# Performance work log

Hardware: AMD Instinct MI355X
Metric: run time of the kernel (lower is better)

The kernel has to match this reference:

```python
import math
import jax
import jax.numpy as jnp
from jax import lax
import numpy as np

D_MODEL = 1024
BATCH = 8
SEQ = 2048
DEPTH = 2

MEM_LEN = 256
ROPE_THETA = 500000.0
ROPE_FRAC = 4
LN_EPS = 1e-5
NEG_INF = -1e30
DEEPNORM_ALPHA = (2 * DEPTH) ** 0.25
DEEPNORM_BETA = (8 * DEPTH) ** -0.25

A_HEADS = 4
A_QK_DIM = D_MODEL // 32
A_V_DIM = 2 * A_QK_DIM
A_QBLK = 128
B_HEADS = 6
B_HEAD_DIM = D_MODEL // 16
B_GROUPS = ((128, 1), (512, 4), (2048, 16))
C_HEADS = 4
C_K_DIM = 3 * D_MODEL // 64
C_V_DIM = 3 * D_MODEL // 32
C_GATE_RANK = 16
C_GATE_TAU = 16.0
C_CHUNK = 16

IN_SPLITS = (
    A_HEADS * 2 * A_QK_DIM, A_HEADS * 2 * A_QK_DIM, A_HEADS * A_V_DIM,
    B_HEADS * B_HEAD_DIM, B_HEADS * B_HEAD_DIM, B_HEADS * B_HEAD_DIM,
    C_HEADS * C_K_DIM, C_HEADS * C_K_DIM, C_HEADS * C_V_DIM, C_HEADS * C_V_DIM,
    C_GATE_RANK,
)
IN_BOUNDS = tuple(int(c) for c in np.cumsum((0,) + IN_SPLITS))
IN_COLS = IN_BOUNDS[-1]
VALUE_SLOTS = (2, 5, 8)

XA_HEADS = 4
XA_HEAD_DIM = D_MODEL // XA_HEADS
F_DENSE = ((8 * D_MODEL // 3 + 127) // 128) * 128
N_EXPERTS = 8
TOP_K = 2
F_MOE = 7 * D_MODEL // 2
N_DENSE = (DEPTH + 1) // 2
N_MOE = DEPTH // 2


def layer_norm(x, g, b):
    xf = x.astype(jnp.float32)
    mu = xf.mean(-1, keepdims=True)
    var = jnp.square(xf - mu).mean(-1, keepdims=True)
    return ((xf - mu) * lax.rsqrt(var + LN_EPS) * g + b).astype(x.dtype)


def rms_norm(x, g):
    xf = x.astype(jnp.float32)
    return (xf * lax.rsqrt(jnp.mean(xf * xf, -1, keepdims=True) + LN_EPS) * g).astype(x.dtype)


def apply_partial_rope(x, positions):
    rot = x.shape[-1] // ROPE_FRAC
    inv_freq = ROPE_THETA ** (-jnp.arange(0, rot, 2, dtype=jnp.float32) / rot)
    ang = positions.astype(jnp.float32)[..., None] * inv_freq
    bshape = ang.shape[:2] + (1,) * (x.ndim - 3) + ang.shape[-1:]
    cos = jnp.cos(ang).reshape(bshape).astype(x.dtype)
    sin = jnp.sin(ang).reshape(bshape).astype(x.dtype)
    x1, x2, xp = x[..., :rot // 2], x[..., rot // 2:rot], x[..., rot:]
    return jnp.concatenate([x1 * cos - x2 * sin, x2 * cos + x1 * sin, xp], axis=-1)


def diff_attention(q, k, v, lam, lam_init, norm_g):
    bsz, seq, heads, _, dqk = q.shape
    nqb = seq // A_QBLK
    scale = dqk ** -0.5
    q_blocks = q.reshape(bsz, nqb, A_QBLK, heads, 2, dqk).transpose(1, 0, 2, 3, 4, 5)
    starts = jnp.arange(nqb, dtype=jnp.int32) * A_QBLK
    kpos = jnp.arange(seq, dtype=jnp.int32)

    def one_block(args):
        qb, start = args
        s = jnp.einsum('bqhmd,bkhmd->bhmqk', qb, k, preferred_element_type=jnp.float32) * scale
        qpos = start + jnp.arange(A_QBLK, dtype=jnp.int32)
        causal = kpos[None, :] <= qpos[:, None]
        p = jax.nn.softmax(jnp.where(causal, s, NEG_INF), axis=-1)
        a = p[:, :, 0] - lam * p[:, :, 1]
        return jnp.einsum('bhqk,bkhd->bqhd', a.astype(v.dtype), v)

    o = lax.map(one_block, (q_blocks, starts))
    o = o.transpose(1, 0, 2, 3, 4).reshape(bsz, seq, heads, v.shape[-1])
    return rms_norm(o, norm_g) * (1.0 - lam_init)


def dilated_group(q, k, v, window, dilation):
    bsz, seq, heads, dh = q.shape
    span = window // dilation
    sub_len = seq // dilation
    nb = -(-sub_len // span)
    pad = nb * span - sub_len

    def to_blocks(t):
        t = t.reshape(bsz, sub_len, dilation, heads, dh).transpose(0, 2, 3, 1, 4)
        t = jnp.pad(t, ((0, 0), (0, 0), (0, 0), (0, pad), (0, 0)))
        return t.reshape(bsz, dilation, heads, nb, span, dh)

    def with_prev(t):
        prev = jnp.pad(t, ((0, 0), (0, 0), (0, 0), (1, 0), (0, 0), (0, 0)))[:, :, :, :-1]
        return jnp.concatenate([prev, t], axis=4)

    qb = to_blocks(q)
    kk = with_prev(to_blocks(k))
    vv = with_prev(to_blocks(v))
    s = jnp.einsum('brhnqd,brhnkd->brhnqk', qb, kk, preferred_element_type=jnp.float32) * dh ** -0.5
    qi = jnp.arange(span)[:, None]
    ki = jnp.arange(2 * span)[None, :]
    dist = qi + span - ki
    band = (dist >= 0) & (dist <= span)
    has_prev = (jnp.arange(nb) > 0)[:, None, None] | (ki >= span)[None]
    valid = band[None] & has_prev
    s = jnp.where(valid, s, NEG_INF)
    m = s.max(-1, keepdims=True)
    p = jnp.exp(s - m)
    l = p.sum(-1, keepdims=True)
    o = jnp.einsum('brhnqk,brhnkd->brhnqd', (p / l).astype(v.dtype), vv)
    lse = (m + jnp.log(l))[..., 0]

    def from_blocks(t):
        t = t.reshape((bsz, dilation, heads, nb * span) + t.shape[5:])[:, :, :, :sub_len]
        t = jnp.moveaxis(t, 3, 1)
        return t.reshape((bsz, seq, heads) + t.shape[4:])

    return from_blocks(o), from_blocks(lse)


def dilated_attention(q, k, v):
    outs, lses = zip(*[dilated_group(q, k, v, w, r) for (w, r) in B_GROUPS])
    wts = jax.nn.softmax(jnp.stack(lses, axis=0), axis=0)
    return jnp.einsum('gbsh,gbshd->bshd', wts.astype(q.dtype), jnp.stack(outs, axis=0))


def gla_chunked(q, k, v, log_a):
    bsz, seq, heads, dk = q.shape
    dv = v.shape[-1]
    n = seq // C_CHUNK

    def to_chunks(t):
        return t.astype(jnp.float32).reshape(bsz, n, C_CHUNK, heads, t.shape[-1]).transpose(0, 3, 1, 2, 4)

    q, k, v, log_a = map(to_chunks, (q, k, v, log_a))
    q = q * dk ** -0.5
    b = jnp.cumsum(log_a, axis=3)
    causal = jnp.tril(jnp.ones((C_CHUNK, C_CHUNK), dtype=bool))
    diff = b[:, :, :, :, None, :] - b[:, :, :, None, :, :]
    decay = jnp.exp(jnp.where(causal[:, :, None], diff, NEG_INF))
    scores = jnp.einsum('bhnid,bhnjd,bhnijd->bhnij', q, k, decay)
    o_intra = jnp.einsum('bhnij,bhnjv->bhniv', scores, v)
    b_last = b[:, :, :, -1]
    u = jnp.einsum('bhncd,bhncv->bhndv', k * jnp.exp(b_last[:, :, :, None] - b), v)

    def step(state, inp):
        g, u_n = inp
        return jnp.exp(g)[..., None] * state + u_n, state

    init = jnp.zeros((bsz, heads, dk, dv), jnp.float32)
    _, s_prev = lax.scan(step, init, (jnp.moveaxis(b_last, 2, 0), jnp.moveaxis(u, 2, 0)))
    s_prev = jnp.moveaxis(s_prev, 0, 2)
    o_inter = jnp.einsum('bhncd,bhndv->bhncv', q * jnp.exp(b), s_prev)
    return (o_intra + o_inter).transpose(0, 2, 3, 1, 4).reshape(bsz, seq, heads, dv)


def hybrid_mixer(x, positions, w_in, lam_q1, lam_k1, lam_q2, lam_k2, lam_init,
                 diff_g, gla_wa2, gla_ba, gla_g, w_out):
    bsz, seq, _ = x.shape
    h = x @ w_in
    qa, ka, va, qb, kb, vb, qc, kc, vc, gc, rc = jnp.split(h, IN_BOUNDS[1:-1], axis=-1)
    qa = apply_partial_rope(qa.reshape(bsz, seq, A_HEADS, 2, A_QK_DIM), positions)
    ka = apply_partial_rope(ka.reshape(bsz, seq, A_HEADS, 2, A_QK_DIM), positions)
    va = va.reshape(bsz, seq, A_HEADS, A_V_DIM)
    f32 = jnp.float32
    lam = (jnp.exp(jnp.sum(lam_q1.astype(f32) * lam_k1.astype(f32)))
           - jnp.exp(jnp.sum(lam_q2.astype(f32) * lam_k2.astype(f32))) + lam_init)
    oa = diff_attention(qa, ka, va, lam, lam_init, diff_g)
    qb = apply_partial_rope(qb.reshape(bsz, seq, B_HEADS, B_HEAD_DIM), positions)
    kb = apply_partial_rope(kb.reshape(bsz, seq, B_HEADS, B_HEAD_DIM), positions)
    vb = vb.reshape(bsz, seq, B_HEADS, B_HEAD_DIM)
    ob = dilated_attention(qb, kb, vb)
    log_a = jax.nn.log_sigmoid((rc @ gla_wa2 + gla_ba).astype(f32)) / C_GATE_TAU
    oc = gla_chunked(qc.reshape(bsz, seq, C_HEADS, C_K_DIM), kc.reshape(bsz, seq, C_HEADS, C_K_DIM),
                     vc.reshape(bsz, seq, C_HEADS, C_V_DIM), log_a.reshape(bsz, seq, C_HEADS, C_K_DIM))
    oc = rms_norm(oc, gla_g).astype(x.dtype) * jax.nn.silu(gc.reshape(bsz, seq, C_HEADS, C_V_DIM))
    o = jnp.concatenate([oa.reshape(bsz, seq, -1), ob.reshape(bsz, seq, -1),
                         oc.reshape(bsz, seq, -1)], axis=-1)
    return o @ w_out


def memory_cross_attention(x, mem, wq, wkv, wo):
    bsz, seq, _ = x.shape
    q = (x @ wq).reshape(bsz, seq, XA_HEADS, XA_HEAD_DIM)
    k, v = jnp.split(mem @ wkv, 2, axis=-1)
    k = k.reshape(bsz, mem.shape[1], XA_HEADS, XA_HEAD_DIM)
    v = v.reshape(bsz, mem.shape[1], XA_HEADS, XA_HEAD_DIM)
    s = jnp.einsum('bqhd,bkhd->bhqk', q, k, preferred_element_type=jnp.float32) * XA_HEAD_DIM ** -0.5
    p = jax.nn.softmax(s, axis=-1)
    o = jnp.einsum('bhqk,bkhd->bqhd', p.astype(v.dtype), v).reshape(bsz, seq, D_MODEL)
    return o @ wo


def swiglu(x, w13, w2):
    gate, up = jnp.split(x @ w13, 2, axis=-1)
    return (jax.nn.silu(gate) * up) @ w2


def moe_swiglu(x, router, w13, w2):
    logits = (x @ router).astype(jnp.float32)
    top_vals, top_idx = lax.top_k(logits, TOP_K)
    top_w = jax.nn.softmax(top_vals, axis=-1)
    gates = jnp.einsum('bsk,bske->bse', top_w, jax.nn.one_hot(top_idx, N_EXPERTS, dtype=jnp.float32))
    out = jnp.zeros_like(x)
    for e in range(N_EXPERTS):
        out = out + gates[..., e:e + 1].astype(x.dtype) * swiglu(x, w13[e], w2[e])
    return out


def setup_inputs(seed: int = 0) -> dict:
    key = jax.random.key(seed)
    ks = jax.random.split(key, 28)

    def nrm(k, shape, scale):
        return jax.random.normal(k, shape, jnp.float32) * scale

    def gain(k, shape):
        return 1.0 + 0.02 * jax.random.normal(k, shape, jnp.float32)

    def bias(k, shape):
        return 0.02 * jax.random.normal(k, shape, jnp.float32)

    col_scale = np.ones((IN_COLS,), np.float32)
    for slot in VALUE_SLOTS:
        col_scale[IN_BOUNDS[slot]:IN_BOUNDS[slot + 1]] = DEEPNORM_BETA
    offset = jax.random.randint(ks[2], (BATCH, 1), 0, 4096, dtype=jnp.int32)
    positions = (offset + jnp.arange(SEQ, dtype=jnp.int32)[None, :]).astype(jnp.int32)
    ds = D_MODEL ** -0.5
    return {
        'x': nrm(ks[0], (BATCH, SEQ, D_MODEL), 1.0),
        'mem': nrm(ks[1], (BATCH, MEM_LEN, D_MODEL), 1.0),
        'positions': positions,
        'w_in': nrm(ks[3], (DEPTH, D_MODEL, IN_COLS), ds) * jnp.asarray(col_scale),
        'lam_q1': nrm(ks[4], (DEPTH, A_QK_DIM), 0.1),
        'lam_k1': nrm(ks[5], (DEPTH, A_QK_DIM), 0.1),
# ... rest of the reference not shown
```

## Files before the change

### kernel.hip

```cpp
#include <hip/hip_runtime.h>
#include <hip/hip_cooperative_groups.h>
#include <cstdio>
#include <cmath>
#include <cstring>
namespace cg = cooperative_groups;

#define DI __device__ __forceinline__
typedef unsigned short u16;
typedef __attribute__((ext_vector_type(8))) short bf16x8;
typedef __attribute__((ext_vector_type(4))) short s16x4;
typedef __attribute__((ext_vector_type(16))) float f32x16;
typedef __attribute__((ext_vector_type(2))) float f32x2;
typedef __attribute__((ext_vector_type(2))) __bf16 bf16x2_t;
typedef __attribute__((ext_vector_type(4))) unsigned u32x4;
typedef __attribute__((ext_vector_type(2))) unsigned u32x2;
#define PH_IDS const int tid = ltid(); const int lane = tid & 63, w = tid >> 6; const int gwave = blockIdx.x * 4 + w; (void)lane; (void)gwave; \
  char* ws = lws(p); char* u = ws + OFF_UNION; u16* xbf = (u16*)(ws + OFF_XBF); float* xf = (float*)(ws + OFF_XF); float* y = (float*)(ws + OFF_Y); int* ctr = (int*)(ws + OFF_CTR); float* lnstats = (float*)(ws + OFF_STATS); (void)lnstats; (void)u; (void)xbf; (void)xf; (void)y; (void)ctr;
#ifndef PROBE_PHASE
#define PROBE_PHASE -1
#endif
#define REP(k) ((PROBE_PHASE == (k)) ? 2 : 1)
#define MFMA32(a, b, c) __builtin_amdgcn_mfma_f32_32x32x16_bf16((a), (b), (c), 0, 0, 0)

constexpr int NTHR = 256;
// ... 442 lines not shown
  }
};

struct EpiMoe2 {
  u16* mo; const int* list; const float* gl; int cnt;
  DI void operator()(f32x16 (&acc)[2][2], int mbase, int nbase, int lane) const {
    const int l32 = lane & 31, hh = lane >> 5;
#pragma unroll
    for (int mt = 0; mt < 2; ++mt)
#pragma unroll
      for (int i = 0; i < 16; ++i) {
        const int r = mbase + mt * 32 + crow(i, hh);
        if (r < cnt) {
          const int tk = list[r]; const float gw = gl[r];
#pragma unroll
          for (int nt = 0; nt < 2; ++nt) mo[(size_t)tk * 1024 + nbase + nt * 32 + l32] = f2bf(gw * acc[mt][nt][i]);
        }
      }
  }
};

DI int dst_row(int n, int mode, int N) {
  if (mode == 0) return n;
  const int F = N >> 1;
  return n < F ? ((n >> 5) * 64 + (n & 31)) : (((n - F) >> 5) * 64 + 32 + ((n - F) & 31));
}
constexpr int TR_TILES = 2 * 2080 + 1408 + 704 + 8 * 1792 + 8 * 896;
DI void get_job(const Params& p, int t, Job& jb, int& lt) {
  char* ws = lws(p);
  if (t < 4160) {
    const int l = t / 2080, r = t % 2080;
    if (r < 800) { jb.src = p.w_in + (size_t)l * 1024 * 3088; jb.dst = (u16*)(ws + OFF_WT_IN) + (size_t)l * INP * 1024; jb.K = 1024; jb.N = 3088; jb.Npad = INP; jb.mode = 0; lt = r; }
    else if (r < 1056) { jb.src = p.w_out + (size_t)l * 1024 * 1024; jb.dst = (u16*)(ws + OFF_WT_OUT) + (size_t)l * 1024 * 1024; jb.K = 1024; jb.N = 1024; jb.Npad = 1024; jb.mode = 0; lt = r - 800; }
    else if (r < 1312) { jb.src = p.xa_wq + (size_t)l * 1024 * 1024; jb.dst = (u16*)(ws + OFF_WT_Q) + (size_t)l * 1024 * 1024; jb.K = 1024; jb.N = 1024; jb.Npad = 1024; jb.mode = 0; lt = r - 1056; }
    else if (r < 1824) { jb.src = p.xa_wkv + (size_t)l * 1024 * 2048; jb.dst = (u16*)(ws + OFF_WT_KV) + (size_t)l * 2048 * 1024; jb.K = 1024; jb.N = 2048; jb.Npad = 2048; jb.mode = 0; lt = r - 1312; }
    else { jb.src = p.xa_wo + (size_t)l * 1024 * 1024; jb.dst = (u16*)(ws + OFF_WT_O) + (size_t)l * 1024 * 1024; jb.K = 1024; jb.N = 1024; jb.Npad = 1024; jb.mode = 0; lt = r - 1824; }
  } else if (t < 5568) { jb.src = p.ffd_w13; jb.dst = (u16*)(ws + OFF_WT_F13); jb.K = 1024; jb.N = 2 * FD; jb.Npad = 2 * FD; jb.mode = 1; lt = t - 4160; }
  else if (t < 6272) { jb.src = p.ffd_w2; jb.dst = (u16*)(ws + OFF_WT_F2); jb.K = FD; jb.N = 1024; jb.Npad = 1024; jb.mode = 0; lt = t - 5568; }
  else if (t < 20608) { const int e = (t - 6272) / 1792; jb.src = p.moe_w13 + (size_t)e * 1024 * 2 * FM; jb.dst = (u16*)(ws + OFF_WT_M13) + (size_t)e * 2 * FM * 1024; jb.K = 1024; jb.N = 2 * FM; jb.Npad = 2 * FM; jb.mode = 1; lt = (t - 6272) % 1792; }
  else { const int e = (t - 20608) / 896; jb.src = p.moe_w2 + (size_t)e * FM * 1024; jb.dst = (u16*)(ws + OFF_WT_M2) + (size_t)e * 1024 * FM; jb.K = FM; jb.N = 1024; jb.Npad = 1024; jb.mode = 0; lt = (t - 20608) % 896; }
}
DI void tr_load(const Job& jb, int lt, float (&v)[16]) {
  const int tid = ltid(); const int tn = jb.Npad >> 6; const int tk = lt / tn, tnn = lt % tn; const int k0 = tk * 64, n0 = tnn * 64;
  const int j = tid & 63;
#pragma unroll
  for (int i = 0; i < 16; ++i) {
    const int k = i * 4 + (tid >> 6);
    v[i] = (n0 + j < jb.N) ? jb.src[(size_t)(k0 + k) * jb.N + n0 + j] : 0.f;
  }
}
DI void tr_store(const Job& jb, int lt, const float (&v)[16], float* ts) {
  const int tid = ltid(); const int tn = jb.Npad >> 6; const int tk = lt / tn, tnn = lt % tn; const int k0 = tk * 64, n0 = tnn * 64;
  const int j = tid & 63;
#pragma unroll
  for (int i = 0; i < 16; ++i) ts[(i * 4 + (tid >> 6)) * 65 + j] = v[i];
  __syncthreads();
  const int nr = tid >> 2; const int drow = (n0 + nr < jb.N) ? dst_row(n0 + nr, jb.mode, jb.N) : (n0 + nr);
#pragma unroll
  for (int cc = 0; cc < 2; ++cc) {
    const int c = (tid & 3) + 4 * cc; const float* t0 = ts + (c * 8) * 65 + nr;
    u32x4 u = {pack2(t0[0], t0[65]), pack2(t0[130], t0[195]), pack2(t0[260], t0[325]), pack2(t0[390], t0[455])};
    *(u32x4*)(jb.dst + (size_t)drow * jb.K + k0 + c * 8) = u;
  }
  __syncthreads();
}
DI void sincos_acc(float ang, float& c, float& s) {
  const double x = (double)ang;
  const double n = rint(x * 0.63661977236758134308);
  double r = fma(-n, 1.57079632679489655800e+00, x);
  r = fma(-n, 6.12323399573676603587e-17, r);
  const double r2 = r * r;
  double sp = -7.6471637318198164759e-13; sp = fma(sp, r2, 1.6059043836821614599e-10); sp = fma(sp, r2, -2.5052108385441718775e-8);
  sp = fma(sp, r2, 2.7557319223985890653e-6); sp = fma(sp, r2, -1.9841269841269841270e-4); sp = fma(sp, r2, 8.3333333333333333333e-3);
  sp = fma(sp, r2, -1.6666666666666666667e-1); const double sv = fma(sp * r2, r, r);
  double cp = 4.7794773323873852974e-14; cp = fma(cp, r2, -1.1470745597729724714e-11); cp = fma(cp, r2, 2.0876756987868098979e-9);
  cp = fma(cp, r2, -2.7557319223985890653e-7); cp = fma(cp, r2, 2.4801587301587301587e-5); cp = fma(cp, r2, -1.3888888888888888889e-3);
  cp = fma(cp, r2, 4.1666666666666666667e-2); cp = fma(cp, r2, -0.5); const double cv = fma(cp, r2, 1.0);
  const int q = ((int)n) & 3;
  const double so = (q == 0) ? sv : (q == 1) ? cv : (q == 2) ? -sv : -cv;
  const double co = (q == 0) ? cv : (q == 1) ? -sv : (q == 2) ? -cv : sv;
  c = (float)co; s = (float)so;
}

DI void softmax_tile(f32x16& S, float sc, float& mrun, float& lrun, float& corr, bf16x8& p0, bf16x8& p1) {
  float tmax = S[0];
#pragma unroll
  for (int i = 1; i < 16; ++i) tmax = fmaxf(tmax, S[i]);
  tmax = fmaxf(tmax, __shfl_xor(tmax, 32));
  const float mnew = fmaxf(mrun, tmax * sc);
  corr = ex2(mrun - mnew);
  float ps = 0.f;
#pragma unroll
  for (int i = 0; i < 16; ++i) { S[i] = ex2(__builtin_fmaf(S[i], sc, -mnew)); ps += S[i]; }
  lrun = lrun * corr + ps; mrun = mnew;
  p0 = pack8(S[0], S[1], S[2], S[3], S[4], S[5], S[6], S[7]);
  p1 = pack8(S[8], S[9], S[10], S[11], S[12], S[13], S[14], S[15]);
}

DI void vperm_store(u16* row, int ch, u32x4 v) {
  const int s = ch >> 1, c = ch & 1;
  u32x2 lo = {v[0], v[1]}, hi = {v[2], v[3]};
  *(u32x2*)(row + 16 * s + 4 * c) = lo;
  *(u32x2*)(row + 16 * s + 8 + 4 * c) = hi;
}

DI void mixA_block(const Params& p, int L, int b, int h, int qblk, float lam, float lam_init, char* smem) {
  const int tid = ltid(), lane = tid & 63, w = tid >> 6, l32 = lane & 31, hh = lane >> 5;
  char* wsl_ = lws(p);
  char* u = wsl_ + OFF_UNION;
  const int q0 = qblk * 128 + w * 32;
  const u16* Q = (const u16*)(u + U_QA) + (size_t)(b * SEQ) * 256 + h * 64;
  const u16* Kg = (const u16*)(u + U_KA) + (size_t)(b * SEQ) * 256 + h * 64;
  const u16* Vg = (const u16*)(u + U_VAT) + (size_t)((b * 4 + h) * 64) * SEQ;
  u16* Ks = (u16*)smem; u16* Vs = Ks + 2 * 64 * 72;
  bf16x8 qf[2][2];
#pragma unroll
  for (int mp = 0; mp < 2; ++mp)
#pragma unroll
    for (int s = 0; s < 2; ++s) qf[mp][s] = ld8(Q + (size_t)(q0 + l32) * 256 + mp * 32 + s * 16 + hh * 8);
  f32x16 O[2][2];
#pragma unroll
  for (int a = 0; a < 2; ++a)
#pragma unroll
    for (int c = 0; c < 2; ++c)
#pragma unroll
      for (int i = 0; i < 16; ++i) O[a][c][i] = 0.f;
  float mrun[2] = {-1e30f, -1e30f}, lrun[2] = {0.f, 0.f};
  const float sc = 0.17677669529663687f * LOG2E;
  const int nkt = 2 * (qblk + 1);
  const int r0 = tid >> 3, ch = tid & 7;
  u32x4 rk[2], rv[2];
#pragma unroll
  for (int i = 0; i < 2; ++i) {
    rk[i] = *(const u32x4*)(Kg + (size_t)(r0 + 32 * i) * 256 + ch * 8);
    rv[i] = *(const u32x4*)(Vg + (size_t)(r0 + 32 * i) * SEQ + ch * 8);
  }
#pragma unroll
  for (int i = 0; i < 2; ++i) { *(u32x4*)(Ks + (r0 + 32 * i) * 72 + ch * 8) = rk[i]; vperm_store(Vs + (r0 + 32 * i) * 72, ch, rv[i]); }
  __syncthreads();
  for (int kt = 0; kt < nkt; ++kt) {
    const int buf = kt & 1;
    if (kt + 1 < nkt) {
      const int k1 = (kt + 1) * 64;
#pragma unroll
      for (int i = 0; i < 2; ++i) {
        rk[i] = *(const u32x4*)(Kg + (size_t)(k1 + r0 + 32 * i) * 256 + ch * 8);
        rv[i] = *(const u32x4*)(Vg + (size_t)(r0 + 32 * i) * SEQ + k1 + ch * 8);
      }
    }
    __builtin_amdgcn_sched_barrier(0);
    const u16* Kb = Ks + buf * 64 * 72; const u16* Vb = Vs + buf * 64 * 72;
#pragma unroll
    for (int ks = 0; ks < 2; ++ks) {
      const int kb = kt * 64 + ks * 32;
      if (kb <= q0) {
        const bool diag = (kb == q0);
        bf16x8 vf[2][2];
#pragma unroll
        for (int mt = 0; mt < 2; ++mt)
#pragma unroll
          for (int s2 = 0; s2 < 2; ++s2) vf[mt][s2] = ld8(Vb + (mt * 32 + l32) * 72 + (ks * 2 + s2) * 16 + hh * 8);
#pragma unroll
        for (int mp = 0; mp < 2; ++mp) {
          f32x16 S;
#pragma unroll
          for (int i = 0; i < 16; ++i) S[i] = 0.f;
          S = MFMA32(ld8(Kb + (ks * 32 + l32) * 72 + mp * 32 + hh * 8), qf[mp][0], S);
          S = MFMA32(ld8(Kb + (ks * 32 + l32) * 72 + mp * 32 + 16 + hh * 8), qf[mp][1], S);
#pragma unroll
          for (int i = 0; i < 16; ++i) S[i] = (diag && crow(i, hh) > l32) ? -1e30f : S[i];
          float corr; bf16x8 pf0, pf1;
          softmax_tile(S, sc, mrun[mp], lrun[mp], corr, pf0, pf1);
#pragma unroll
          for (int mt = 0; mt < 2; ++mt) {
#pragma unroll
            for (int i = 0; i < 16; ++i) O[mp][mt][i] *= corr;
            O[mp][mt] = MFMA32(vf[mt][0], pf0, O[mp][mt]);
            O[mp][mt] = MFMA32(vf[mt][1], pf1, O[mp][mt]);
          }
        }
      }
    }
    if (kt + 1 < nkt) {
      u16* Kn = Ks + (buf ^ 1) * 64 * 72; u16* Vn = Vs + (buf ^ 1) * 64 * 72;
#pragma unroll
      for (int i = 0; i < 2; ++i) { *(u32x4*)(Kn + (r0 + 32 * i) * 72 + ch * 8) = rk[i]; vperm_store(Vn + (r0 + 32 * i) * 72, ch, rv[i]); }
    }
    __syncthreads();
  }
  const float l0 = lrun[0] + __shfl_xor(lrun[0], 32), l1 = lrun[1] + __shfl_xor(lrun[1], 32);
  const float i0 = 1.f / l0, i1 = lam / l1;
  float ssq = 0.f;
#pragma unroll
  for (int mt = 0; mt < 2; ++mt)
#pragma unroll
    for (int i = 0; i < 16; ++i) { const float o = O[0][mt][i] * i0 - O[1][mt][i] * i1; O[0][mt][i] = o; ssq += o * o; }
  ssq += __shfl_xor(ssq, 32);
  const float rs = rsqrtf(ssq * (1.f / 64.f) + LN_EPS) * (1.f - lam_init);
  const float* gg = p.diff_g + L * 64;
  u16* om = (u16*)(u + U_OMIX) + (size_t)(b * SEQ + q0 + l32) * 1024 + h * 64;
#pragma unroll
  for (int mt = 0; mt < 2; ++mt)
#pragma unroll
    for (int g = 0; g < 4; ++g) {
      const int dv = mt * 32 + 8 * g + 4 * hh;
      store4bf(om + dv, O[0][mt][4 * g] * rs * gg[dv], O[0][mt][4 * g + 1] * rs * gg[dv + 1], O[0][mt][4 * g + 2] * rs * gg[dv + 2], O[0][mt][4 * g + 3] * rs * gg[dv + 3]);
    }
}

DI void mixB_block(const Params& p, int b, int h, int g, int sb, char* smem) {
  const int tid = ltid(), lane = tid & 63, w = tid >> 6, l32 = lane & 31, hh = lane >> 5;
  char* wsl_ = lws(p);
  char* u = wsl_ + OFF_UNION;
  const int rsh = 2 * g; const int r = 1 << rsh; const int sub_len = SEQ >> rsh; const int tpr = sub_len >> 5;
  const int rho = (sb * 4) / tpr, it0 = (sb * 4) % tpr; const int i0 = it0 * 32;
  const u16* Q = (const u16*)(u + U_QB) + (size_t)(b * SEQ) * 384 + h * 64;
  const u16* Kg = (const u16*)(u + U_KB) + (size_t)(b * SEQ) * 384 + h * 64;
  const u16* Vg = (const u16*)(u + U_VBT) + (size_t)g * MTOK * 384 + (size_t)((b * 6 + h) * 64) * SEQ + rho * sub_len;
  u16* Ks = (u16*)smem; u16* Vs = Ks + 256 * 72;
  const int kbase = i0 - 128;
#pragma unroll
  for (int i = 0; i < 8; ++i) {
    const int c = tid + 256 * i;
    { const int row = c >> 3, ch = c & 7; const int ki = kbase + row;
      if (ki >= 0) *(u32x4*)(Ks + row * 72 + ch * 8) = *(const u32x4*)(Kg + (size_t)(ki * r + rho) * 384 + ch * 8); }
    { const int dv = c >> 5, ch = c & 31; const int ki = kbase + ch * 8;
      if (ki >= 0) vperm_store(Vs + dv * 264, ch, *(const u32x4*)(Vg + (size_t)dv * SEQ + ki)); }
  }
  const int iq = i0 + w * 32;
  const int tq = (iq + l32) * r + rho;
  bf16x8 qf[4];
#pragma unroll
  for (int s = 0; s < 4; ++s) qf[s] = ld8(Q + (size_t)tq * 384 + s * 16 + hh * 8);
  __syncthreads();
  f32x16 O[2];
#pragma unroll
  for (int a = 0; a < 2; ++a)
#pragma unroll
    for (int i = 0; i < 16; ++i) O[a][i] = 0.f;
  float mrun = -1e30f, lrun = 0.f;
  const float sc = 0.125f * LOG2E;
  for (int kt = 0; kt < 5; ++kt) {
    const int lb = 32 * w + 32 * kt;
    if (kbase + lb < 0) continue;
    f32x16 S;
#pragma unroll
    for (int i = 0; i < 16; ++i) S[i] = 0.f;
#pragma unroll
    for (int s = 0; s < 4; ++s) S = MFMA32(ld8(Ks + (lb + l32) * 72 + s * 16 + hh * 8), qf[s], S);
#pragma unroll
    for (int i = 0; i < 16; ++i) {
      const int kk = crow(i, hh);
      const bool bad = (kt == 0 && kk < l32) || (kt == 4 && kk > l32);
      S[i] = bad ? -1e30f : S[i];
    }
    float corr; bf16x8 pf0, pf1;
    softmax_tile(S, sc, mrun, lrun, corr, pf0, pf1);
#pragma unroll
    for (int mt = 0; mt < 2; ++mt) {
#pragma unroll
      for (int i = 0; i < 16; ++i) O[mt][i] *= corr;
      O[mt] = MFMA32(ld8(Vs + (mt * 32 + l32) * 264 + lb + hh * 8), pf0, O[mt]);
      O[mt] = MFMA32(ld8(Vs + (mt * 32 + l32) * 264 + lb + 16 + hh * 8), pf1, O[mt]);
    }
  }
  const float lt = lrun + __shfl_xor(lrun, 32);
  const float inv = 1.f / lt;
  const size_t tok = (size_t)b * SEQ + tq;
  u16* po = (u16*)(u + U_PBO) + (size_t)g * MTOK * 384 + tok * 384 + h * 64;
#pragma unroll
  for (int mt = 0; mt < 2; ++mt)
#pragma unroll
    for (int gq = 0; gq < 4; ++gq) {
      const int dv = mt * 32 + 8 * gq + 4 * hh;
      store4bf(po + dv, O[mt][4 * gq] * inv, O[mt][4 * gq + 1] * inv, O[mt][4 * gq + 2] * inv, O[mt][4 * gq + 3] * inv);
    }
  if (hh == 0) {
    float* lse = (float*)(wsl_ + OFF_LSE) + (size_t)g * MTOK * 8;
    lse[tok * 8 + h] = (mrun + __builtin_amdgcn_logf(lt)) * LN2;
  }
  __syncthreads();
}

DI void gla_item(const Params& p, int L, int b, int h, int vg, char* smem) {
  const int tid = ltid(), lane = tid & 63, w = tid >> 6;
  char* wsl_ = lws(p);
  const int kg = lane & 15, vl = lane >> 4;
  char* u = wsl_ + OFF_UNION;
  const u16* hc = (const u16*)(u + U_HC);
  const float* rc = (const float*)(wsl_ + OFF_RC);
  float* go = (float*)(u + U_GLAO);
  float* a_s = (float*)smem;
  float* k_s = a_s + 64 * 48;
  float* q_s = k_s + 64 * 48;
  float* vs = q_s + 64 * 48;
  float* os = vs + 64 * 16;
  float* rcs = os + 64 * 16;
  float wcol[16]; float ba = 0.f;
  const int sd = tid % 48, stg = tid / 48;
  if (tid < 192) {
#pragma unroll
    for (int j = 0; j < 16; ++j) wcol[j] = p.gla_wa2[(size_t)L * 16 * 192 + j * 192 + h * 48 + sd];
    ba = p.gla_ba[L * 192 + h * 48 + sd];
  } else {
#pragma unroll
    for (int j = 0; j < 16; ++j) wcol[j] = 0.f;
  }
  float S0 = 0.f, S1 = 0.f, S2 = 0.f;
  const float qsc = 0.14433756729740643f;
  float4 rcv; u32x2 qv[3], kv[3], vv;
  const int t4 = tid >> 2, p4 = tid & 3;
  {
    const size_t rowb = (size_t)b * SEQ;
    rcv = *(const float4*)(rc + (rowb + t4) * 16 + p4 * 4);
#pragma unroll
    for (int i = 0; i < 3; ++i) { const int c = tid + 256 * i; const int tk = c / 12, pt = c % 12; qv[i] = *(const u32x2*)(hc + (rowb + tk) * 1152 + h * 48 + pt * 4); kv[i] = *(const u32x2*)(hc + (rowb + tk) * 1152 + 192 + h * 48 + pt * 4); }
    vv = *(const u32x2*)(hc + (rowb + t4) * 1152 + 384 + h * 96 + vg * 16 + p4 * 4);
  }
  for (int seg = 0; seg < SEQ / 64; ++seg) {
    const size_t rowb = (size_t)b * SEQ + seg * 64;
    *(float4*)(rcs + t4 * 16 + p4 * 4) = rcv;
#pragma unroll
    for (int i = 0; i < 3; ++i) {
      const int c = tid + 256 * i; const int tk = c / 12, pt = c % 12; const int o = tk * 48 + pt * 4;
      *(float4*)(k_s + o) = make_float4(__uint_as_float(kv[i][0] << 16), __uint_as_float(kv[i][0] & 0xffff0000u), __uint_as_float(kv[i][1] << 16), __uint_as_float(kv[i][1] & 0xffff0000u));
      *(float4*)(q_s + o) = make_float4(__uint_as_float(qv[i][0] << 16) * qsc, __uint_as_float(qv[i][0] & 0xffff0000u) * qsc, __uint_as_float(qv[i][1] << 16) * qsc, __uint_as_float(qv[i][1] & 0xffff0000u) * qsc);
    }
    {
      float4 vf4 = make_float4(__uint_as_float(vv[0] << 16), __uint_as_float(vv[0] & 0xffff0000u), __uint_as_float(vv[1] << 16), __uint_as_float(vv[1] & 0xffff0000u));
      *(float4*)(vs + t4 * 16 + p4 * 4) = vf4;
    }
    __syncthreads();
    if (seg + 1 < SEQ / 64) {
      const size_t rn = rowb + 64;
      rcv = *(const float4*)(rc + (rn + t4) * 16 + p4 * 4);
#pragma unroll
      for (int i = 0; i < 3; ++i) { const int c = tid + 256 * i; const int tk = c / 12, pt = c % 12; qv[i] = *(const u32x2*)(hc + (rn + tk) * 1152 + h * 48 + pt * 4); kv[i] = *(const u32x2*)(hc + (rn + tk) * 1152 + 192 + h * 48 + pt * 4); }
      vv = *(const u32x2*)(hc + (rn + t4) * 1152 + 384 + h * 96 + vg * 16 + p4 * 4);
    }
    __builtin_amdgcn_sched_barrier(0);
// ... 130 lines not shown
      const bf16x8 vf0 = ld8(Vt + (32 * w + l32) * 40 + hh * 8), vf1 = ld8(Vt + (32 * w + l32) * 40 + 16 + hh * 8);
      f32x16 OT;
#pragma unroll
      for (int i = 0; i < 16; ++i) OT[i] = 0.f;
      OT = MFMA32(vf0, pA0, OT);
      OT = MFMA32(vf1, pA1, OT);
      const bf16x8 sa0 = pack8(S0[0], S0[1], S0[2], S0[3], S0[4], S0[5], S0[6], S0[7]);
      const bf16x8 sa1 = pack8(S0[8], S0[9], S0[10], S0[11], S0[12], S0[13], S0[14], S0[15]);
      const bf16x8 sa2 = pack8(S1[0], S1[1], S1[2], S1[3], S1[4], S1[5], S1[6], S1[7]);
      OT = MFMA32(sa0, ld8(QbP + l32 * 56 + hh * 8), OT);
      OT = MFMA32(sa1, ld8(QbP + l32 * 56 + 16 + hh * 8), OT);
      OT = MFMA32(sa2, ld8(QbP + l32 * 56 + 32 + hh * 8), OT);
      float* od = go + (rowb + l32) * 384 + h * 96 + 32 * w + 4 * hh;
#pragma unroll
      for (int g = 0; g < 4; ++g) *(float4*)(od + 8 * g) = make_float4(OT[4 * g], OT[4 * g + 1], OT[4 * g + 2], OT[4 * g + 3]);
#pragma unroll
      for (int i = 0; i < 16; ++i) { S0[i] *= ebl[crow(i, hh)]; S1[i] *= ebl[32 + crow(i, hh)]; }
      S0 = MFMA32(ld8(KlT + l32 * 40 + hh * 8), vf0, S0);
      S0 = MFMA32(ld8(KlT + l32 * 40 + 16 + hh * 8), vf1, S0);
      S1 = MFMA32(ld8(KlT + (32 + l32) * 40 + hh * 8), vf0, S1);
      S1 = MFMA32(ld8(KlT + (32 + l32) * 40 + 16 + hh * 8), vf1, S1);
    }
    __syncthreads();
  }
#undef GL_LOAD
}

DI void xattn_block(const Params& p, int L, int b, int h, int qb64, char* smem) {
  const int tid = ltid(), lane = tid & 63, w = tid >> 6, l32 = lane & 31, hh = lane >> 5;
  char* wsl_ = lws(p);
  const int qt2 = w >> 1, dvh = w & 1;
  char* u = wsl_ + OFF_UNION;
  const u16* Qg = (const u16*)(u + U_QXA) + (size_t)(b * SEQ + qb64 * 64) * 1024 + h * 256;
  const u16* Kg = (const u16*)(wsl_ + OFF_KXA) + (size_t)L * 2048 * 1024 + (size_t)(b * 256) * 1024 + h * 256;
  const u16* Vg = (const u16*)(wsl_ + OFF_VXAT) + (size_t)L * 2048 * 1024 + (size_t)(b * 1024 + h * 256) * 256;
  u16* Qs = (u16*)smem; u16* Ks = Qs + 64 * 264; u16* Vs = Ks + 32 * 264;
  {
    u32x4 t8[8];
#pragma unroll
    for (int i = 0; i < 8; ++i) { const int c = tid + 256 * i; t8[i] = *(const u32x4*)(Qg + (size_t)(c >> 5) * 1024 + (c & 31) * 8); }
#pragma unroll
    for (int i = 0; i < 8; ++i) { const int c = tid + 256 * i; *(u32x4*)(Qs + (c >> 5) * 264 + (c & 31) * 8) = t8[i]; }
  }
  u32x4 rk[4], rk2[4], rv[4];
#pragma unroll
  for (int i = 0; i < 4; ++i) {
    const int c = tid + 256 * i;
    rk[i] = *(const u32x4*)(Kg + (size_t)(c >> 5) * 1024 + (c & 31) * 8);
    rv[i] = *(const u32x4*)(Vg + (size_t)(c >> 2) * 256 + (c & 3) * 8);
    rk2[i] = *(const u32x4*)(Kg + (size_t)(32 + (c >> 5)) * 1024 + (c & 31) * 8);
  }
  f32x16 O[4];
#pragma unroll
  for (int a = 0; a < 4; ++a)
#pragma unroll
    for (int i = 0; i < 16; ++i) O[a][i] = 0.f;
  float mrun = -1e30f, lrun = 0.f;
  const float sc = 0.0625f * LOG2E;
#pragma unroll 1
  for (int kt = 0; kt < 8; ++kt) {
#pragma unroll
    for (int i = 0; i < 4; ++i) {
      const int c = tid + 256 * i;
      *(u32x4*)(Ks + (c >> 5) * 264 + (c & 31) * 8) = rk[i];
      vperm_store(Vs + (c >> 2) * 40, c & 3, rv[i]);
    }
    __syncthreads();
    {
      const int k1 = (kt < 7 ? kt + 1 : 7) * 32, k2 = (kt < 6 ? kt + 2 : 7) * 32;
#pragma unroll
      for (int i = 0; i < 4; ++i) {
        const int c = tid + 256 * i;
        rk[i] = rk2[i];
        rk2[i] = *(const u32x4*)(Kg + (size_t)(k2 + (c >> 5)) * 1024 + (c & 31) * 8);
        rv[i] = *(const u32x4*)(Vg + (size_t)(c >> 2) * 256 + k1 + (c & 3) * 8);
      }
    }
    __builtin_amdgcn_sched_barrier(0);
    f32x16 S;
#pragma unroll
    for (int i = 0; i < 16; ++i) S[i] = 0.f;
#pragma unroll
    for (int s = 0; s < 16; ++s) S = MFMA32(ld8(Ks + l32 * 264 + s * 16 + hh * 8), ld8(Qs + (qt2 * 32 + l32) * 264 + s * 16 + hh * 8), S);
    float corr; bf16x8 pf0, pf1;
    softmax_tile(S, sc, mrun, lrun, corr, pf0, pf1);
#pragma unroll
    for (int mt = 0; mt < 4; ++mt) {
#pragma unroll
      for (int i = 0; i < 16; ++i) O[mt][i] *= corr;
      O[mt] = MFMA32(ld8(Vs + (dvh * 128 + mt * 32 + l32) * 40 + hh * 8), pf0, O[mt]);
      O[mt] = MFMA32(ld8(Vs + (dvh * 128 + mt * 32 + l32) * 40 + 16 + hh * 8), pf1, O[mt]);
    }
    __syncthreads();
  }
  const float lt = lrun + __shfl_xor(lrun, 32);
  const float inv = 1.f / lt;
  u16* od = (u16*)(u + U_OMIX) + (size_t)(b * SEQ + qb64 * 64 + qt2 * 32 + l32) * 1024 + h * 256 + dvh * 128;
#pragma unroll
  for (int mt = 0; mt < 4; ++mt)
#pragma unroll
    for (int g = 0; g < 4; ++g) store4bf(od + mt * 32 + 8 * g + 4 * hh, O[mt][4 * g] * inv, O[mt][4 * g + 1] * inv, O[mt][4 * g + 2] * inv, O[mt][4 * g + 3] * inv);
}

DI void ln_row(float4 (&v)[4], const float4 (&gv)[4], const float4 (&bv)[4], float& mean_o, float& rstd_o) {
  float s = 0.f, q = 0.f;
#pragma unroll
  for (int j = 0; j < 4; ++j) { s += v[j].x + v[j].y + v[j].z + v[j].w; q += v[j].x * v[j].x + v[j].y * v[j].y + v[j].z * v[j].z + v[j].w * v[j].w; }
#pragma unroll
  for (int o = 32; o > 0; o >>= 1) { s += __shfl_xor(s, o); q += __shfl_xor(q, o); }
  const float mean = s * (1.f / 1024.f);
  const float var = fmaxf(q * (1.f / 1024.f) - mean * mean, 0.f);
  const float rstd = rsqrtf(var + LN_EPS);
  mean_o = mean; rstd_o = rstd;
#pragma unroll
  for (int j = 0; j < 4; ++j) {
    v[j].x = (v[j].x - mean) * rstd * gv[j].x + bv[j].x; v[j].y = (v[j].y - mean) * rstd * gv[j].y + bv[j].y;
    v[j].z = (v[j].z - mean) * rstd * gv[j].z + bv[j].z; v[j].w = (v[j].w - mean) * rstd * gv[j].w + bv[j].w;
  }
}
#define LN_LOAD_GB(g, bb) float4 gv[4], bv[4]; _Pragma("unroll") for (int j = 0; j < 4; ++j) { gv[j] = *(const float4*)((g) + j * 256 + lane * 4); bv[j] = *(const float4*)((bb) + j * 256 + lane * 4); }
#define LN_LOAD_ROW(dst, row) { _Pragma("unroll") for (int j = 0; j < 4; ++j) dst[j] = *(const float4*)(y + (size_t)(row) * 1024 + j * 256 + lane * 4); }
#define LN_STORE_ROW(v, row) { _Pragma("unroll") for (int j = 0; j < 4; ++j) { \
    u32x2 o_ = {pack2(v[j].x, v[j].y), pack2(v[j].z, v[j].w)}; *(u32x2*)(xbf + (size_t)(row) * 1024 + j * 256 + lane * 4) = o_; } \
    if (lane == 0) *(float2*)(lnstats + (size_t)(row) * 2) = make_float2(mean_, rstd_); }

DI unsigned bar_ld(unsigned* q) { return __hip_atomic_load(q, __ATOMIC_RELAXED, __HIP_MEMORY_SCOPE_AGENT); }
DI unsigned bar_add(unsigned* q, unsigned v) { return __hip_atomic_fetch_add(q, v, __ATOMIC_RELAXED, __HIP_MEMORY_SCOPE_AGENT); }
template <class P_> DI void gbar(const P_& p, unsigned round) {
  asm volatile("s_waitcnt vmcnt(0)" ::: "memory");
  __syncthreads();
  if (threadIdx.x == 0) {
    unsigned* bar = (unsigned*)(lws(p) + OFF_BAR);
    __builtin_amdgcn_fence(__ATOMIC_RELEASE, "agent");
    asm volatile("s_waitcnt vmcnt(0)" ::: "memory");
    const unsigned g = blockIdx.x & 7u, nloc = gridDim.x >> 3;
    const unsigned old = bar_add(bar + 64 * g, 1u);
    if (old + 1u == round * nloc) {
      const unsigned o2 = bar_add(bar + 64 * 8, 1u);
      if (o2 + 1u == round * 8u) {
#pragma unroll
        for (int j = 0; j < 8; ++j) bar_add(bar + 64 * (9 + j), 1u);
      }
    }
    while (bar_ld(bar + 64 * (9 + g)) < round) __builtin_amdgcn_s_sleep(1);
    __builtin_amdgcn_fence(__ATOMIC_ACQUIRE, "agent");
    asm volatile("s_waitcnt vmcnt(0)" ::: "memory");
  }
  __syncthreads();
}

DI bool st_tile(int i, int xcd, int nM, int nN, int NB, int& mt, int& nt) {
  const int T = 8 * NB; const int sl = i / T, within = i % T; const int st = sl * 8 + xcd;
  const int SM = nM >> 3; const int S = SM * (nN / NB);
  if (st >= S) return false;
  const int sm = st % SM, sn = st / SM;
  mt = sm * 8 + (within & 7); nt = sn * NB + (within >> 3);
  return true;
}

__global__ void __launch_bounds__(NTHR, 2) mega(Params p) {
  cg::grid_group grid = cg::this_grid();
  __shared__ __attribute__((aligned(16))) char smem[SMEM_BYTES];
  __shared__ int s_item;
  __shared__ int s_cnt[8];
  __shared__ int s_base[8];
  const int nblk = gridDim.x, blk = blockIdx.x;
  const int nwave = nblk * 4;

// ... 92 lines not shown
          __builtin_amdgcn_s_setprio(3);
          gla_mfma_item(p, L, item >> 2, item & 3, smem);
          __builtin_amdgcn_s_setprio(0);
        } else if (item < 544) {
          const int a = item - 32; const int qblk = 15 - (a >> 5), bh = a & 31;
          mixA_block(p, L, bh >> 2, bh & 3, qblk, lam, p.lam_init[L], smem);
        } else {
          const int bi = item - 544; const int g = bi / 768, rem = bi % 768; const int bh = rem >> 4, sb = rem & 15;
          mixB_block(p, bh / 6, bh % 6, g, sb, smem);
        }
      }
      if (rep_ + 1 < REP(2)) gbar(p, ++bar_round);
    }
    gbar(p, ++bar_round);
    for (int rep_ = 0; rep_ < REP(3); ++rep_) {
      PH_IDS
      const float* lse = (const float*)(ws + OFF_LSE);
      const u16* pbo = (const u16*)(u + U_PBO); const float* go = (const float*)(u + U_GLAO); const u16* hc = (const u16*)(u + U_HC);
      u16* om = (u16*)(u + U_OMIX);
      const float* gg = p.gla_g + L * 96;
      for (int tok0 = gwave; tok0 < MTOK; tok0 += nwave) {
        int tok = tok0; asm volatile("" : "+v"(tok));
#pragma unroll
        for (int hd = 0; hd < 6; ++hd) {
          const float l0 = lse[(size_t)tok * 8 + hd], l1 = lse[(size_t)MTOK * 8 + (size_t)tok * 8 + hd], l2 = lse[(size_t)2 * MTOK * 8 + (size_t)tok * 8 + hd];
          const float mx = fmaxf(l0, fmaxf(l1, l2));
          const float w0 = __expf(l0 - mx), w1 = __expf(l1 - mx), w2 = __expf(l2 - mx);
          const float inv = 1.f / (w0 + w1 + w2);
          const size_t o = (size_t)tok * 384 + hd * 64 + lane;
          const float v = (w0 * bf2f(pbo[o]) + w1 * bf2f(pbo[(size_t)MTOK * 384 + o]) + w2 * bf2f(pbo[(size_t)2 * MTOK * 384 + o])) * inv;
          om[(size_t)tok * 1024 + 256 + hd * 64 + lane] = f2bf(v);
        }
#pragma unroll
        for (int hd = 0; hd < 4; ++hd) {
          const float o0 = go[(size_t)tok * 384 + hd * 96 + lane];
          const float o1 = lane < 32 ? go[(size_t)tok * 384 + hd * 96 + 64 + lane] : 0.f;
          const float ssq = wave_sum(o0 * o0 + o1 * o1);
          const float rs = rsqrtf(ssq * (1.f / 96.f) + LN_EPS);
          const float g0 = bf2f(hc[(size_t)tok * 1152 + 768 + hd * 96 + lane]);
          om[(size_t)tok * 1024 + 640 + hd * 96 + lane] = f2bf(o0 * rs * gg[lane] * (g0 / (1.f + __expf(-g0))));
          if (lane < 32) {
            const float g1 = bf2f(hc[(size_t)tok * 1152 + 768 + hd * 96 + 64 + lane]);
            om[(size_t)tok * 1024 + 640 + hd * 96 + 64 + lane] = f2bf(o1 * rs * gg[64 + lane] * (g1 / (1.f + __expf(-g1))));
          }
        }
      }
      if (rep_ + 1 < REP(3)) gbar(p, ++bar_round);
    }
    gbar(p, ++bar_round);
    for (int rep_ = 0; rep_ < REP(4); ++rep_) {
      PH_IDS
      EpiResidT er{L == 0 ? p.x : (const float*)y, lnstats, p.ln_ffn_g, p.ln_ffn_b, y, L};
      for (int i = blk >> 3; ; i += nblk >> 3) {
        int mt, nt; if (!st_tile(i, blk & 7, 128, 8, 8, mt, nt)) break;
        gemm_tile_sw(RowPlain{(const u16*)(u + U_OMIX), 1024}, (const u16*)(ws + OFF_WT_OUT) + (size_t)L * 1024 * 1024, 1024, 1024, mt * 128, nt * 128, (u16*)smem, er);
      }
      if (rep_ + 1 < REP(4)) gbar(p, ++bar_round);
    }
    gbar(p, ++bar_round);
    for (int rep_ = 0; rep_ < REP(5); ++rep_) {
      PH_IDS
      const float* g = p.ln_mix_g + L * 1024; const float* bb = p.ln_mix_b + L * 1024;
      LN_LOAD_GB(g, bb)
      float4 v[4], nx[4];
      int row = gwave;
      LN_LOAD_ROW(v, (row < MTOK ? row : MTOK - 1))
      while (row < MTOK) {
        const int r2 = row + nwave;
        LN_LOAD_ROW(nx, (r2 < MTOK ? r2 : MTOK - 1))
        __builtin_amdgcn_sched_barrier(0);
        float mean_, rstd_; ln_row(v, gv, bv, mean_, rstd_);
        LN_STORE_ROW(v, row)
#pragma unroll
        for (int j = 0; j < 4; ++j) v[j] = nx[j];
        row = r2;
      }
      if (rep_ + 1 < REP(5)) gbar(p, ++bar_round);
    }
    gbar(p, ++bar_round);
    for (int rep_ = 0; rep_ < REP(6); ++rep_) {
      PH_IDS
      EpiBfT eq{(u16*)(u + U_QXA), 1024};
      for (int i = blk >> 3; ; i += nblk >> 3) {
        int mt, nt; if (!st_tile(i, blk & 7, 128, 8, 8, mt, nt)) break;
        gemm_tile_sw(RowPlain{xbf, 1024}, (const u16*)(ws + OFF_WT_Q) + (size_t)L * 1024 * 1024, 1024, 1024, mt * 128, nt * 128, (u16*)smem, eq);
      }
      if (rep_ + 1 < REP(6)) gbar(p, ++bar_round);
    }
    gbar(p, ++bar_round);
    for (int rep_ = 0; rep_ < REP(7); ++rep_) {
      PH_IDS
      for (int it = blockIdx.x; it < 1024; it += nblk) {
        const int qb = it & 31, bh = it >> 5;
        xattn_block(p, L, bh >> 2, bh & 3, qb, smem);
      }
      if (rep_ + 1 < REP(7)) gbar(p, ++bar_round);
    }
    gbar(p, ++bar_round);
    for (int rep_ = 0; rep_ < REP(8); ++rep_) {
      PH_IDS
      EpiResidT er{y, lnstats, p.ln_mix_g + L * 1024, p.ln_mix_b + L * 1024, y, 1};
      for (int i = blk >> 3; ; i += nblk >> 3) {
        int mt, nt; if (!st_tile(i, blk & 7, 128, 8, 8, mt, nt)) break;
        gemm_tile_sw(RowPlain{(const u16*)(u + U_OMIX), 1024}, (const u16*)(ws + OFF_WT_O) + (size_t)L * 1024 * 1024, 1024, 1024, mt * 128, nt * 128, (u16*)smem, er);
      }
      if (rep_ + 1 < REP(8)) gbar(p, ++bar_round);
    }
    gbar(p, ++bar_round);
    for (int rep_ = 0; rep_ < REP(9); ++rep_) {
      PH_IDS
      const float* g = p.ln_xa_g + L * 1024; const float* bb = p.ln_xa_b + L * 1024;
      const int rpb = (MTOK + nblk - 1) / nblk;
      const int r0 = blk * rpb, r1 = (r0 + rpb < MTOK) ? r0 + rpb : MTOK;
      float* rt = (float*)smem;
      int* ent = (int*)(smem + 32768);
      if (L == 1) {
        for (int i = tid; i < 8192; i += NTHR) { const int e = i & 7, c = i >> 3; rt[e * 1024 + c] = p.moe_router[i]; }
        if (tid < 8) s_cnt[tid] = 0;
        __syncthreads();
      }
      LN_LOAD_GB(g, bb)
      float4 v[4], nx[4];
      int row = r0 + w;
      LN_LOAD_ROW(v, (row < MTOK ? row : MTOK - 1))
      for (; row < r1; row += 4) {
        LN_LOAD_ROW(nx, (row + 4 < MTOK ? row + 4 : MTOK - 1))
        __builtin_amdgcn_sched_barrier(0);
        float mean_, rstd_; ln_row(v, gv, bv, mean_, rstd_);
        LN_STORE_ROW(v, row)
        if (L == 1) {
          float lg[8];
#pragma unroll
          for (int e = 0; e < 8; ++e) {
            float a = 0.f;
#pragma unroll
            for (int j = 0; j < 4; ++j) { const float4 rv = *(const float4*)(rt + e * 1024 + j * 256 + lane * 4); a += v[j].x * rv.x + v[j].y * rv.y + v[j].z * rv.z + v[j].w * rv.w; }
            lg[e] = wave_sum(a);
          }
          if (lane == 0) {
            int e1 = 0; float v1 = lg[0];
#pragma unroll
            for (int e = 1; e < 8; ++e) if (lg[e] > v1) { v1 = lg[e]; e1 = e; }
            int e2 = -1; float v2 = -3.0e38f;
#pragma unroll
            for (int e = 0; e < 8; ++e) if (e != e1 && lg[e] > v2) { v2 = lg[e]; e2 = e; }
            const float ee = expf(v2 - v1); const float w1 = 1.f / (1.f + ee), w2 = ee / (1.f + ee);
            const int li = (row - r0) * 2;
            const int s1 = atomicAdd(&s_cnt[e1], 1); const int s2 = atomicAdd(&s_cnt[e2], 1);
            ent[li * 4 + 0] = row * 2; ent[li * 4 + 1] = e1; ent[li * 4 + 2] = s1; ent[li * 4 + 3] = __float_as_int(w1);
            ent[li * 4 + 4] = row * 2 + 1; ent[li * 4 + 5] = e2; ent[li * 4 + 6] = s2; ent[li * 4 + 7] = __float_as_int(w2);
          }
        }
#pragma unroll
        for (int j = 0; j < 4; ++j) v[j] = nx[j];
      }
      if (L == 1) {
        __syncthreads();
        if (tid < 8) s_base[tid] = atomicAdd(&ctr[8 + tid], s_cnt[tid]);
        __syncthreads();
        int* list = (int*)(ws + OFF_LIST); float* gl = (float*)(ws + OFF_GLIST);
        const int ne = (r1 - r0) * 2;
        for (int i = tid; i < ne; i += NTHR) {
          const int e = ent[i * 4 + 1]; const int pos = s_base[e] + ent[i * 4 + 2];
          list[e * MTOK + pos] = ent[i * 4 + 0]; gl[e * MTOK + pos] = __int_as_float(ent[i * 4 + 3]);
        }
        __syncthreads();
      }
      if (rep_ + 1 < REP(9)) gbar(p, ++bar_round);
    }
    gbar(p, ++bar_round);
    if (L == 0) {
      for (int rep_ = 0; rep_ < REP(10); ++rep_) {
        PH_IDS
        EpiSwiglu es{(u16*)u, FD, 0};
        for (int i = blk >> 3; ; i += nblk >> 3) {
          int mt, nt; if (!st_tile(i, blk & 7, 128, 22, 2, mt, nt)) break;
          gemm_tile256(RowPlain{xbf, 1024}, (const u16*)(ws + OFF_WT_F13), 1024, 1024, mt * 128, nt * 256, (u16*)smem, es);
        }
        if (rep_ + 1 < REP(10)) gbar(p, ++bar_round);
// ... 144 lines not shown
```

Baseline: 3.784 ms.

## Fuse cross-attention Q projection with attention and hoist softmax scaling

```diff
diff --git a/kernel.hip b/kernel.hip
--- a/kernel.hip
+++ b/kernel.hip
@@ -548,16 +548,16 @@
   c = (float)co; s = (float)so;
 }
 
-DI void softmax_tile(f32x16& S, float sc, float& mrun, float& lrun, float& corr, bf16x8& p0, bf16x8& p1) {
+DI void softmax_tile(f32x16& S, float& mrun, float& lrun, float& corr, bf16x8& p0, bf16x8& p1) {
   float tmax = S[0];
 #pragma unroll
   for (int i = 1; i < 16; ++i) tmax = fmaxf(tmax, S[i]);
   tmax = fmaxf(tmax, __shfl_xor(tmax, 32));
-  const float mnew = fmaxf(mrun, tmax * sc);
+  const float mnew = fmaxf(mrun, tmax);
   corr = ex2(mrun - mnew);
   float ps = 0.f;
 #pragma unroll
-  for (int i = 0; i < 16; ++i) { S[i] = ex2(__builtin_fmaf(S[i], sc, -mnew)); ps += S[i]; }
+  for (int i = 0; i < 16; ++i) { S[i] = ex2(S[i] - mnew); ps += S[i]; }
   lrun = lrun * corr + ps; mrun = mnew;
   p0 = pack8(S[0], S[1], S[2], S[3], S[4], S[5], S[6], S[7]);
   p1 = pack8(S[8], S[9], S[10], S[11], S[12], S[13], S[14], S[15]);
@@ -634,9 +634,9 @@
           S = MFMA32(ld8(Kb + (ks * 32 + l32) * 72 + mp * 32 + hh * 8), qf[mp][0], S);
           S = MFMA32(ld8(Kb + (ks * 32 + l32) * 72 + mp * 32 + 16 + hh * 8), qf[mp][1], S);
 #pragma unroll
-          for (int i = 0; i < 16; ++i) S[i] = (diag && crow(i, hh) > l32) ? -1e30f : S[i];
+          for (int i = 0; i < 16; ++i) { const float v = S[i] * sc; S[i] = (diag && crow(i, hh) > l32) ? -1e30f : v; }
           float corr; bf16x8 pf0, pf1;
-          softmax_tile(S, sc, mrun[mp], lrun[mp], corr, pf0, pf1);
+          softmax_tile(S, mrun[mp], lrun[mp], corr, pf0, pf1);
 #pragma unroll
           for (int mt = 0; mt < 2; ++mt) {
 #pragma unroll
@@ -716,12 +716,12 @@
     for (int s = 0; s < 4; ++s) S = MFMA32(ld8(Ks + (lb + l32) * 72 + s * 16 + hh * 8), qf[s], S);
 #pragma unroll
     for (int i = 0; i < 16; ++i) {
-      const int kk = crow(i, hh);
+      const float v = S[i] * sc; const int kk = crow(i, hh);
       const bool bad = (kt == 0 && kk < l32) || (kt == 4 && kk > l32);
-      S[i] = bad ? -1e30f : S[i];
+      S[i] = bad ? -1e30f : v;
     }
     float corr; bf16x8 pf0, pf1;
-    softmax_tile(S, sc, mrun, lrun, corr, pf0, pf1);
+    softmax_tile(S, mrun, lrun, corr, pf0, pf1);
 #pragma unroll
     for (int mt = 0; mt < 2; ++mt) {
 #pragma unroll
@@ -1018,8 +1018,10 @@
     for (int i = 0; i < 16; ++i) S[i] = 0.f;
 #pragma unroll
     for (int s = 0; s < 16; ++s) S = MFMA32(ld8(Ks + l32 * 264 + s * 16 + hh * 8), ld8(Qs + (qt2 * 32 + l32) * 264 + s * 16 + hh * 8), S);
+#pragma unroll
+    for (int i = 0; i < 16; ++i) S[i] *= sc;
     float corr; bf16x8 pf0, pf1;
-    softmax_tile(S, sc, mrun, lrun, corr, pf0, pf1);
+    softmax_tile(S, mrun, lrun, corr, pf0, pf1);
 #pragma unroll
     for (int mt = 0; mt < 4; ++mt) {
 #pragma unroll
@@ -1278,19 +1280,15 @@
       PH_IDS
       EpiBfT eq{(u16*)(u + U_QXA), 1024};
       for (int i = blk >> 3; ; i += nblk >> 3) {
-        int mt, nt; if (!st_tile(i, blk & 7, 128, 8, 8, mt, nt)) break;
-        gemm_tile_sw(RowPlain{xbf, 1024}, (const u16*)(ws + OFF_WT_Q) + (size_t)L * 1024 * 1024, 1024, 1024, mt * 128, nt * 128, (u16*)smem, eq);
+        int mt, hd; if (!st_tile(i, blk & 7, 128, 4, 4, mt, hd)) break;
+        gemm_tile_sw(RowPlain{xbf, 1024}, (const u16*)(ws + OFF_WT_Q) + (size_t)L * 1024 * 1024, 1024, 1024, mt * 128, hd * 256, (u16*)smem, eq);
+        gemm_tile_sw(RowPlain{xbf, 1024}, (const u16*)(ws + OFF_WT_Q) + (size_t)L * 1024 * 1024, 1024, 1024, mt * 128, hd * 256 + 128, (u16*)smem, eq);
+        asm volatile("s_waitcnt vmcnt(0)" ::: "memory");
+        __syncthreads();
+        xattn_block(p, L, mt >> 4, hd, (mt & 15) * 2, smem);
+        xattn_block(p, L, mt >> 4, hd, (mt & 15) * 2 + 1, smem);
       }
       if (rep_ + 1 < REP(6)) gbar(p, ++bar_round);
-    }
-    gbar(p, ++bar_round);
-    for (int rep_ = 0; rep_ < REP(7); ++rep_) {
-      PH_IDS
-      for (int it = blockIdx.x; it < 1024; it += nblk) {
-        const int qb = it & 31, bh = it >> 5;
-        xattn_block(p, L, bh >> 2, bh & 3, qb, smem);
-      }
-      if (rep_ + 1 < REP(7)) gbar(p, ++bar_round);
     }
     gbar(p, ++bar_round);
     for (int rep_ = 0; rep_ < REP(8); ++rep_) {
```

Result: faster. 3.670 ms (-3.0%).
